# Kernel optimization log

Hardware: AMD Instinct MI355X
Metric: run time of the kernel (lower is better)

The kernel has to match this reference:

```python
"""Hybrid autoregressive decoder trunk: DEPTH layers with parallel head groups (Hymba-style).

Each layer: RMSNorm -> ONE combined input projection whose columns are partitioned into
  (a) MoBA block-sparse causal attention group (6 heads x 64, NoPE),
  (b) Mamba-2 SSD group (6 heads x 64, 2 B/C groups, state 128, causal depthwise conv on x/B/C,
      chunked scan, SiLU gate + gated RMSNorm),
  (c) multi-scale causal pooling group (4 channel groups x 64, trailing windows 2/4/8/16),
-> concatenation over head groups -> ONE output projection -> residual add,
then RMSNorm -> dense SwiGLU FFN -> residual add. A final RMSNorm closes the trunk.

Inputs: x (BATCH, SEQ, D_MODEL) float32 plus per-layer parameters stacked on a leading DEPTH axis.
Output: (BATCH, SEQ, D_MODEL).
"""
import math
import jax, jax.numpy as jnp
from jax import lax

D_MODEL = 1024
BATCH = 8
SEQ = 2048
DEPTH = 4

ATTN_HEADS = 6
ATTN_HEAD_DIM = 64
ATTN_WIDTH = ATTN_HEADS * ATTN_HEAD_DIM
MOBA_BLOCK = 256
MOBA_TOPK = 3
MOBA_QUERY_CHUNK = 64
SSD_HEADS = 6
SSD_HEAD_DIM = 64
SSD_WIDTH = SSD_HEADS * SSD_HEAD_DIM
SSD_GROUPS = 2
SSD_STATE = 128
SSD_CONV = 4
SSD_CHUNK = 128
XBC_WIDTH = SSD_WIDTH + 2 * SSD_GROUPS * SSD_STATE
POOL_WINDOWS = (2, 4, 8, 16)
POOL_GROUPS = len(POOL_WINDOWS)
POOL_GROUP_DIM = 64
POOL_WIDTH = POOL_GROUPS * POOL_GROUP_DIM
MIX_WIDTH = ATTN_WIDTH + SSD_WIDTH + POOL_WIDTH
IN_PROJ_WIDTH = 3 * ATTN_WIDTH + SSD_WIDTH + XBC_WIDTH + SSD_HEADS + POOL_WIDTH
FFN_HIDDEN = ((8 * D_MODEL // 3 + 255) // 256) * 256
NORM_EPS = 1e-6
NEG_INF = -1e30


def rmsnorm(x, g):
    xf = x.astype(jnp.float32)
    xf = xf * lax.rsqrt(jnp.mean(xf * xf, axis=-1, keepdims=True) + NORM_EPS)
    return xf.astype(x.dtype) * g


def causal_depthwise_conv(x, w, b):
    k_width, ch = w.shape
    y = lax.conv_general_dilated(
        x, w[:, None, :], window_strides=(1,), padding=[(k_width - 1, 0)],
        dimension_numbers=('NWC', 'WIO', 'NWC'), feature_group_count=ch)
    return y + b


def moba_attention(q, k, v):
    bsz, n_heads, seq, hd = q.shape
    n_blocks = -(-seq // MOBA_BLOCK)
    pad = n_blocks * MOBA_BLOCK - seq
    k_p = jnp.pad(k, ((0, 0), (0, 0), (0, pad), (0, 0)))
    v_p = jnp.pad(v, ((0, 0), (0, 0), (0, pad), (0, 0)))
    k_blocks = k_p.reshape(bsz, n_heads, n_blocks, MOBA_BLOCK, hd)
    v_blocks = v_p.reshape(bsz, n_heads, n_blocks, MOBA_BLOCK, hd)
    k_mean = jnp.mean(k_blocks, axis=3)
    n_sel = min(MOBA_TOPK, n_blocks)
    scale = hd ** -0.5
    b_idx = jnp.arange(bsz)[:, None, None, None]
    h_idx = jnp.arange(n_heads)[None, :, None, None]
    block_ids = jnp.arange(n_blocks)

    def query_chunk(c):
        q0 = c * MOBA_QUERY_CHUNK
        qc = lax.dynamic_slice_in_dim(q, q0, MOBA_QUERY_CHUNK, axis=2)
        blk = q0 // MOBA_BLOCK
        gate = jnp.einsum('bhqd,bhnd->bhqn', qc, k_mean).astype(jnp.float32)
        gate = jnp.where(block_ids < blk, gate, NEG_INF)
        _, idx = lax.top_k(gate, n_sel)
        valid = jnp.arange(n_sel) < blk
        k_sel = k_blocks[b_idx, h_idx, idx]
        v_sel = v_blocks[b_idx, h_idx, idx]
        s_sel = jnp.einsum('bhqd,bhqnkd->bhqnk', qc, k_sel).astype(jnp.float32) * scale
        s_sel = jnp.where(valid[:, None], s_sel, NEG_INF)
        s_sel = s_sel.reshape(bsz, n_heads, MOBA_QUERY_CHUNK, n_sel * MOBA_BLOCK)
        k_own = lax.dynamic_index_in_dim(k_blocks, blk, axis=2, keepdims=False)
        v_own = lax.dynamic_index_in_dim(v_blocks, blk, axis=2, keepdims=False)
        s_own = jnp.einsum('bhqd,bhkd->bhqk', qc, k_own).astype(jnp.float32) * scale
        q_pos = q0 + jnp.arange(MOBA_QUERY_CHUNK)
        k_pos = blk * MOBA_BLOCK + jnp.arange(MOBA_BLOCK)
        s_own = jnp.where(k_pos[None, :] <= q_pos[:, None], s_own, NEG_INF)
        p = jax.nn.softmax(jnp.concatenate([s_sel, s_own], axis=-1), axis=-1).astype(v.dtype)
        p_sel = p[..., :n_sel * MOBA_BLOCK].reshape(bsz, n_heads, MOBA_QUERY_CHUNK, n_sel, MOBA_BLOCK)
        p_own = p[..., n_sel * MOBA_BLOCK:]
        return (jnp.einsum('bhqnk,bhqnkd->bhqd', p_sel, v_sel)
                + jnp.einsum('bhqk,bhkd->bhqd', p_own, v_own))

    out = lax.map(query_chunk, jnp.arange(seq // MOBA_QUERY_CHUNK))
    return out.transpose(1, 0, 3, 2, 4).reshape(bsz, seq, n_heads * hd)


def ssd_mixer(xbc, z, dt_raw, conv_w, conv_b, dt_bias, a_log, d_skip, norm_w):
    bsz, seq, _ = xbc.shape
    n_chunks = seq // SSD_CHUNK
    rep = SSD_HEADS // SSD_GROUPS
    xbc = jax.nn.silu(causal_depthwise_conv(xbc, conv_w, conv_b)).astype(jnp.float32)
    xs, b_in, c_in = jnp.split(xbc, [SSD_WIDTH, SSD_WIDTH + SSD_GROUPS * SSD_STATE], axis=-1)
    x_h = xs.reshape(bsz, seq, SSD_HEADS, SSD_HEAD_DIM)
    b_h = jnp.repeat(b_in.reshape(bsz, seq, SSD_GROUPS, SSD_STATE), rep, axis=2)
    c_h = jnp.repeat(c_in.reshape(bsz, seq, SSD_GROUPS, SSD_STATE), rep, axis=2)
    dt = jax.nn.softplus(dt_raw.astype(jnp.float32) + dt_bias.astype(jnp.float32))
    a = -jnp.exp(a_log.astype(jnp.float32))

    def chunks(t):
        return t.reshape((bsz, n_chunks, SSD_CHUNK) + t.shape[2:])

    xdt = chunks(x_h * dt[..., None])
    b_c, c_c = chunks(b_h), chunks(c_h)
    a_cum = jnp.cumsum(chunks(dt * a).transpose(0, 3, 1, 2), axis=-1)
    causal = jnp.tril(jnp.ones((SSD_CHUNK, SSD_CHUNK), dtype=bool))
    decay = jnp.exp(jnp.where(causal, a_cum[..., :, None] - a_cum[..., None, :], -jnp.inf))
    y_diag = jnp.einsum('bclhn,bcshn,bhcls,bcshp->bclhp', c_c, b_c, decay, xdt)
    decay_to_end = jnp.exp(a_cum[..., -1:] - a_cum)
    states = jnp.einsum('bclhn,bhcl,bclhp->bchpn', b_c, decay_to_end, xdt)
    chunk_decay = jnp.exp(a_cum[..., -1])

    def step(h, inp):
        st, d = inp
        return h * d[..., None, None] + st, h

    _, prev = lax.scan(step, jnp.zeros_like(states[:, 0]),
                       (states.transpose(1, 0, 2, 3, 4), chunk_decay.transpose(2, 0, 1)))
    prev = prev.transpose(1, 0, 2, 3, 4)
    y_off = jnp.einsum('bclhn,bchpn,bhcl->bclhp', c_c, prev, jnp.exp(a_cum))
    y = (y_diag + y_off).reshape(bsz, seq, SSD_HEADS, SSD_HEAD_DIM) + x_h * d_skip.astype(jnp.float32)[:, None]
    y = y.reshape(bsz, seq, SSD_WIDTH) * jax.nn.silu(z.astype(jnp.float32))
    yg = y.reshape(bsz, seq, SSD_GROUPS, SSD_WIDTH // SSD_GROUPS)
    yg = yg * lax.rsqrt(jnp.mean(yg * yg, axis=-1, keepdims=True) + NORM_EPS)
    return (yg.reshape(bsz, seq, SSD_WIDTH) * norm_w.astype(jnp.float32)).astype(z.dtype)


def pool_mixer(p, pool_w, pool_scale):
    bsz, seq, _ = p.shape
    pg = p.astype(jnp.float32).reshape(bsz, seq, POOL_GROUPS, POOL_GROUP_DIM)
    csum = jnp.concatenate([jnp.zeros_like(pg[:, :1]), jnp.cumsum(pg, axis=1)], axis=1)
    t = jnp.arange(seq)[:, None]
    win = jnp.asarray(POOL_WINDOWS, dtype=jnp.int32)[None, :]
    start = jnp.maximum(t + 1 - win, 0)
    lower = csum[:, start, jnp.arange(POOL_GROUPS)[None, :], :]
    count = jnp.minimum(t + 1, win).astype(jnp.float32)
    mean = (csum[:, 1:] - lower) / count[None, :, :, None]
    mixed = jnp.einsum('bsgc,gcd->bsgd', mean - pg, pool_w.astype(jnp.float32))
    return (mixed.reshape(bsz, seq, POOL_WIDTH) * pool_scale.astype(jnp.float32)).astype(p.dtype)


def hybrid_layer(x, norm_mix, w_in, conv_w, conv_b, dt_bias, a_log, d_skip, ssd_norm,
                 pool_w, pool_scale, w_out, norm_ffn, w_gate_up, w_down):
    bsz, seq, _ = x.shape
    h = rmsnorm(x, norm_mix)
    u = h @ w_in
    sizes = (ATTN_WIDTH, ATTN_WIDTH, ATTN_WIDTH, SSD_WIDTH, XBC_WIDTH, SSD_HEADS, POOL_WIDTH)
    offsets = []
    acc = 0
    for s in sizes[:-1]:
        acc += s
        offsets.append(acc)
    q, k, v, z, xbc, dt_raw, p_in = jnp.split(u, offsets, axis=-1)

    def heads(t):
        return t.reshape(bsz, seq, ATTN_HEADS, ATTN_HEAD_DIM).transpose(0, 2, 1, 3)

    y_attn = moba_attention(heads(q), heads(k), heads(v))
    y_ssd = ssd_mixer(xbc, z, dt_raw, conv_w, conv_b, dt_bias, a_log, d_skip, ssd_norm)
    y_pool = pool_mixer(p_in, pool_w, pool_scale)
    x = x + jnp.concatenate([y_attn, y_ssd, y_pool], axis=-1) @ w_out
    h = rmsnorm(x, norm_ffn)
    gate, up = jnp.split(h @ w_gate_up, 2, axis=-1)
    return x + (jax.nn.silu(gate) * up) @ w_down


def setup_inputs(seed: int = 0) -> dict:
    key = jax.random.key(seed)
    ks = jax.random.split(key, 16)
    nrm = jax.random.normal
    dt0 = jnp.exp(jax.random.uniform(ks[5], (DEPTH, SSD_HEADS), minval=math.log(1e-3), maxval=math.log(1e-1)))
    return {
        'x': nrm(ks[0], (BATCH, SEQ, D_MODEL), jnp.float32),
        'norm_mix': 1.0 + 0.05 * nrm(ks[1], (DEPTH, D_MODEL), jnp.float32),
        'w_in': nrm(ks[2], (DEPTH, D_MODEL, IN_PROJ_WIDTH), jnp.float32) * D_MODEL ** -0.5,
        'conv_w': nrm(ks[3], (DEPTH, SSD_CONV, XBC_WIDTH), jnp.float32) * SSD_CONV ** -0.5,
        'conv_b': 0.02 * nrm(ks[4], (DEPTH, XBC_WIDTH), jnp.float32),
        'dt_bias': dt0 + jnp.log(-jnp.expm1(-dt0)),
        'a_log': jnp.log(jax.random.uniform(ks[6], (DEPTH, SSD_HEADS), minval=1.0, maxval=16.0)),
        'd_skip': 1.0 + 0.1 * nrm(ks[7], (DEPTH, SSD_HEADS), jnp.float32),
        'ssd_norm': 1.0 + 0.05 * nrm(ks[8], (DEPTH, SSD_WIDTH), jnp.float32),
        'pool_w': nrm(ks[9], (DEPTH, POOL_GROUPS, POOL_GROUP_DIM, POOL_GROUP_DIM), jnp.float32) * POOL_GROUP_DIM ** -0.5,
        'pool_scale': 1.0 + 0.1 * nrm(ks[10], (DEPTH, POOL_WIDTH), jnp.float32),
        'w_out': nrm(ks[11], (DEPTH, MIX_WIDTH, D_MODEL), jnp.float32) * MIX_WIDTH ** -0.5,
        'norm_ffn': 1.0 + 0.05 * nrm(ks[12], (DEPTH, D_MODEL), jnp.float32),
        'w_gate_up': nrm(ks[13], (DEPTH, D_MODEL, 2 * FFN_HIDDEN), jnp.float32) * D_MODEL ** -0.5,
        'w_down': nrm(ks[14], (DEPTH, FFN_HIDDEN, D_MODEL), jnp.float32) * FFN_HIDDEN ** -0.5,
        'norm_final': 1.0 + 0.05 * nrm(ks[15], (D_MODEL,), jnp.float32),
    }


def reference(x, norm_mix, w_in, conv_w, conv_b, dt_bias, a_log, d_skip, ssd_norm,
              pool_w, pool_scale, w_out, norm_ffn, w_gate_up, w_down, norm_final):
    for l in range(DEPTH):
        x = hybrid_layer(x, norm_mix[l], w_in[l], conv_w[l], conv_b[l], dt_bias[l], a_log[l],
                         d_skip[l], ssd_norm[l], pool_w[l], pool_scale[l], w_out[l],
                         norm_ffn[l], w_gate_up[l], w_down[l])
    return rmsnorm(x, norm_final)
```

## Files before the change

### kernel.hip

```cpp
#include <hip/hip_runtime.h>
#include <hip/hip_cooperative_groups.h>
#include <cstdio>
#include <cstdint>
namespace cg = cooperative_groups;
#ifndef EPI_REP
#define EPI_REP 0
#endif
namespace pg8 {
#define PG8_LAS __attribute__((address_space(3)))
typedef unsigned short bf16_t;
typedef short bf16x8 __attribute__((ext_vector_type(8)));
typedef float f32x4 __attribute__((ext_vector_type(4)));
typedef unsigned u32x4 __attribute__((ext_vector_type(4)));
constexpr int BM = 256, BK = 64, HALF = 128, HTB = HALF * BK * 2  , STAGE_BYTES = 8 * HTB, NXCD = 8, WGM = 8;

__host__ __device__ __forceinline__ int lds_byte(int r, int c) { const int st = (r >> 4) * 2 + (c >> 5), rr = r & 15, cc = c & 31, ob = rr * 64 + cc * 2; return st * 1024 + (ob ^ (((ob >> 9) & 1) << 5)); }
__host__ __device__ __forceinline__ void stage_rc(int b, int& R, int& C) { const int st = b / 1024, sb = b % 1024, swz = sb ^ (((sb >> 9) & 1) << 5); R = (st >> 1) * 16 + swz / 64; C = (st & 1) * 32 + (swz % 64) / 2; }
__host__ __device__ __forceinline__ int perm32(int rho) { const int n = rho >> 4, i = rho & 15; return 8 * (i >> 2) + 4 * n + (i & 3); }

struct Unit { int pm, pn; };
struct Gemm { const bf16_t* A; const bf16_t* Bt; int M, N, K; };

struct StaticOrder {
    int nM, nN, nwg, G, c;
// ... 233 lines not shown
constexpr int UQ = 0, UK = 384, UV = 768, UZ = 1152, UXS = 1536, UP = 2432;
constexpr int XBC = 896;
constexpr float EPS = 1e-6f;
constexpr size_t MiB = 1u << 20;
constexpr size_t WS_CTL = 0;
constexpr size_t WS_WIN = 1 * MiB, WS_WOUT = 23 * MiB, WS_WGU = 31 * MiB, WS_WD = 75 * MiB;
constexpr size_t WS_DTW = 97 * MiB, WS_PWT = WS_DTW + 128 * 1024, WS_KM = WS_DTW + 256 * 1024, WS_CD = WS_DTW + 512 * 1024;
constexpr size_t WS_DT = 98 * MiB, WS_H = 99 * MiB, WS_U = 131 * MiB, WS_ST = 219 * MiB, WS_PREV = 243 * MiB, WS_RS = 255 * MiB, WS_XB = 266 * MiB, WS_END = 298 * MiB;
constexpr int LDS_BYTES = 147456;
#ifndef NAIVE_ATTN
#define NAIVE_ATTN 0
#endif
#ifndef NAIVE_SSD
#define NAIVE_SSD 0
#endif
#ifndef NAIVE_POOL
#define NAIVE_POOL 0
#endif
#ifndef DUP_S
#define DUP_S 0
#endif
#ifndef SYNC_REP
#define SYNC_REP 1
#endif
#ifndef DUP_MIX
#define DUP_MIX 0
#endif
constexpr int NPH = 7;
constexpr int N_PHASES = 2 + DEPTH * NPH;

__device__ __forceinline__ float bf2f(unsigned short u) { return __builtin_bit_cast(float, (unsigned)u << 16); }
__device__ __forceinline__ unsigned f2bf(float f) { unsigned u = __builtin_bit_cast(unsigned, f); return (u + 0x7fffu + ((u >> 16) & 1u)) >> 16; }
__device__ __forceinline__ unsigned pk2(float lo, float hi) { return f2bf(lo) | (f2bf(hi) << 16); }
#define SWZ_XOR(v, m) __builtin_bit_cast(float, __builtin_amdgcn_ds_swizzle(__builtin_bit_cast(int, (v)), ((m) << 10) | 0x1f))
__device__ __forceinline__ float half_sum(float v) { v += SWZ_XOR(v, 1); v += SWZ_XOR(v, 2); v += SWZ_XOR(v, 4); v += SWZ_XOR(v, 8); v += SWZ_XOR(v, 16); return v; }
__device__ __forceinline__ float wave_sum(float v) {
    v = half_sum(v);
    return __builtin_bit_cast(float, __builtin_amdgcn_readlane(__builtin_bit_cast(int, v), 0)) + __builtin_bit_cast(float, __builtin_amdgcn_readlane(__builtin_bit_cast(int, v), 32));
}
__device__ __forceinline__ float wave_max(float v) {
    v = fmaxf(v, SWZ_XOR(v, 1)); v = fmaxf(v, SWZ_XOR(v, 2)); v = fmaxf(v, SWZ_XOR(v, 4)); v = fmaxf(v, SWZ_XOR(v, 8)); v = fmaxf(v, SWZ_XOR(v, 16));
    return fmaxf(__builtin_bit_cast(float, __builtin_amdgcn_readlane(__builtin_bit_cast(int, v), 0)), __builtin_bit_cast(float, __builtin_amdgcn_readlane(__builtin_bit_cast(int, v), 32)));
}
__device__ __forceinline__ float silu(float g) { return g / (1.f + __expf(-g)); }

struct Params { const float* in[16]; float* out; unsigned char* ws; int ph_lo, ph_hi; };
enum { I_X = 0, I_NMIX, I_WIN, I_CONVW, I_CONVB, I_DTB, I_ALOG, I_DSKIP, I_SSDN, I_POOLW, I_POOLS, I_WOUT, I_NFFN, I_WGU, I_WD, I_NFIN };

typedef float f32x2v __attribute__((ext_vector_type(2)));
__device__ __forceinline__ void transpose_item(const float* W, int srcN, int c0, int ncols, const float* gk, int k0, bf16* WT, int dstK, int n0, LAS float* scr, int lane) {
    const int cq = lane & 31, kr = lane >> 5;
    if (c0 >= 0) {
        const float* src = W + (size_t)(k0 + kr) * srcN + c0 + 2 * cq;
#pragma unroll 16
        for (int i = 0; i < 32; ++i) { f32x2v v = {0.f, 0.f};
            if (2 * cq < ncols) v = *(const f32x2v*)(src + (size_t)(2 * i) * srcN);
            scr[(2 * i + kr) * 65 + 2 * cq] = v.x; scr[(2 * i + kr) * 65 + 2 * cq + 1] = v.y; }
    }
    asm volatile("s_waitcnt lgkmcnt(0)" ::: "memory");
    const int c = lane & 7;
    f32x4 g0 = {1.f, 1.f, 1.f, 1.f}, g1 = g0;
    if (gk) { g0 = *(const f32x4*)(gk + k0 + 8 * c); g1 = *(const f32x4*)(gk + k0 + 8 * c + 4); }
#pragma unroll
    for (int j = 0; j < 8; ++j) { const int n = (lane >> 3) + 8 * j; const LAS float* s = scr + (8 * c) * 65 + n;
        v4u o = {0u, 0u, 0u, 0u};
        if (c0 >= 0) { o.x = pk2(s[0 * 65] * g0.x, s[1 * 65] * g0.y); o.y = pk2(s[2 * 65] * g0.z, s[3 * 65] * g0.w); o.z = pk2(s[4 * 65] * g1.x, s[5 * 65] * g1.y); o.w = pk2(s[6 * 65] * g1.z, s[7 * 65] * g1.w); }
        *(v4u*)(WT + (size_t)(n0 + n) * dstK + k0 + 8 * c) = o; }
    asm volatile("s_waitcnt lgkmcnt(0)" ::: "memory");
}
__device__ __forceinline__ void phase_prologue(const Params& P, LAS unsigned char* lds, int bid, int G, int tid, int wid, int lane) {
    LAS float* scr = (LAS float*)lds + wid * (64 * 65);
    const int gw = bid * 8 + wid, nw = G * 8;
    for (int it = gw; it < DEPTH * 3072; it += nw) {
        const int l = it / 3072; int r = it % 3072;
        if (r < 704) { const int nb = r >> 4, kb = r & 15, n0 = nb * 64; const int c0 = nb < 38 ? n0 : (nb < 42 ? n0 + 6 : (nb == 42 ? 2432 : -1));
            transpose_item(P.in[I_WIN] + (size_t)l * D * INW, INW, c0, nb == 42 ? 6 : 64, P.in[I_NMIX] + l * D, kb * 64, (bf16*)(P.ws + WS_WIN) + (size_t)l * NIN * D, D, n0, scr, lane); }
        else if (r < 960) { r -= 704; const int nb = r >> 4, kb = r & 15;
            transpose_item(P.in[I_WOUT] + (size_t)l * D * D, D, nb * 64, 64, nullptr, kb * 64, (bf16*)(P.ws + WS_WOUT) + (size_t)l * D * D, D, nb * 64, scr, lane); }
        else if (r < 2368) { r -= 960; const int nb = r >> 4, kb = r & 15, n0 = nb * 64, pn = n0 >> 8, rr = n0 & 255; const int c0 = rr < 128 ? 128 * pn + rr : FF + 128 * pn + (rr - 128);
            transpose_item(P.in[I_WGU] + (size_t)l * D * NGU, NGU, c0, 64, P.in[I_NFFN] + l * D, kb * 64, (bf16*)(P.ws + WS_WGU) + (size_t)l * NGU * D, D, n0, scr, lane); }
        else { r -= 2368; const int nb = r / 44, kb = r % 44;
            transpose_item(P.in[I_WD] + (size_t)l * FF * D, D, nb * 64, 64, nullptr, kb * 64, (bf16*)(P.ws + WS_WD) + (size_t)l * D * FF, FF, nb * 64, scr, lane); }
    }
    const int gt = bid * 512 + tid, nt = G * 512;
    { bf16* XB = (bf16*)(P.ws + WS_XB); float* RS = (float*)(P.ws + WS_RS);
      for (int row = bid * 8 + wid; row < T; row += G * 8) {
          const float* xr = P.in[I_X] + (size_t)row * D + 4 * lane; float s = 0.f;
          v2u* o8 = (v2u*)(XB + (size_t)row * D + 4 * lane);
#pragma unroll
          for (int j = 0; j < 4; ++j) { const f32x4 v = *(const f32x4*)(xr + 256 * j); s += (v.x * v.x + v.y * v.y) + (v.z * v.z + v.w * v.w); v2u o; o.x = pk2(v.x, v.y); o.y = pk2(v.z, v.w); o8[64 * j] = o; }
          s = wave_sum(s);
          if (lane < 16) RS[(size_t)row * 16 + lane] = lane == 0 ? s : 0.f;
      } }
    bf16* pwt = (bf16*)(P.ws + WS_PWT);
    for (int i = gt; i < DEPTH * 4 * 64 * 64; i += nt) { const int lg = i >> 12, d = (i >> 6) & 63, c = i & 63; pwt[i] = (bf16)f2bf(P.in[I_POOLW][(lg * 64 + c) * 64 + d]); }
}

__device__ __forceinline__ void phase_norm(const Params& P, int l, int mode, int bid, int G, int wid, int lane) {
    const bf16* XB = (const bf16*)(P.ws + WS_XB); const float* g = P.in[I_NFIN];
    f32x4 gv[4];
#pragma unroll
    for (int j = 0; j < 4; ++j) gv[j] = *(const f32x4*)(g + 4 * lane + 256 * j);
    for (int row = bid * 8 + wid; row < T; row += G * 8) {
        const v2u* xr = (const v2u*)(XB + (size_t)row * D + 4 * lane);
        f32x4 v[4]; float s = 0.f;
#pragma unroll
        for (int j = 0; j < 4; ++j) { const v2u q = xr[64 * j]; v[j] = (f32x4){bf2f(q.x & 0xffff), bf2f(q.x >> 16), bf2f(q.y & 0xffff), bf2f(q.y >> 16)}; s += (v[j].x * v[j].x + v[j].y * v[j].y) + (v[j].z * v[j].z + v[j].w * v[j].w); }
        const float rstd = rsqrtf(wave_sum(s) * (1.f / D) + EPS);
#pragma unroll
        for (int j = 0; j < 4; ++j) *(f32x4*)(P.out + (size_t)row * D + 4 * lane + 256 * j) = (v[j] * rstd) * gv[j];
    }
}
typedef float f32x16 __attribute__((ext_vector_type(16)));
typedef short s16x8 __attribute__((ext_vector_type(8)));
typedef short s16x4 __attribute__((ext_vector_type(4)));
typedef short v4i16_t __attribute__((ext_vector_type(4)));
#define MFMA32(a, b, c) __builtin_amdgcn_mfma_f32_32x32x16_bf16((a), (b), (c), 0, 0, 0)
__device__ __forceinline__ s16x4 lds_tr(LAS const unsigned char* p) { return __builtin_bit_cast(s16x4, __builtin_amdgcn_ds_read_tr16_b64_v4i16((LAS v4i16_t*)p)); }
__device__ __forceinline__ float xhalf_sum(float v) { float a = v, b = v; asm volatile("s_nop 1\n\tv_permlane32_swap_b32 %0, %1" : "+v"(a), "+v"(b)); return a + b; }
__device__ __forceinline__ float xhalf_max(float v) { float a = v, b = v; asm volatile("s_nop 1\n\tv_permlane32_swap_b32 %0, %1" : "+v"(a), "+v"(b)); return fmaxf(a, b); }
typedef float f32x2_t __attribute__((ext_vector_type(2)));
typedef __bf16 bf16x2_t __attribute__((ext_vector_type(2)));
__device__ __forceinline__ unsigned cvtpk(float lo, float hi) { const f32x2_t v = {lo, hi}; const bf16x2_t b = __builtin_convertvector(v, bf16x2_t); return __builtin_bit_cast(unsigned, b); }
constexpr int AT_KS = 144;
constexpr int AT_BLK = 256 * AT_KS;
constexpr int AT_K0 = 0, AT_V0 = AT_BLK, AT_KM = 2 * AT_BLK, AT_PART = AT_KM + 8 * 64 * 4;
__device__ __forceinline__ void attn_unit(const Params& P, int b, int h, int blk, LAS unsigned char* lds, int tid, int wid, int lane) {
    const bf16* U = (const bf16*)(P.ws + WS_U); bf16* MIX = (bf16*)(P.ws + WS_H);
    const int r = lane & 31, hh = lane >> 5;
    const size_t row0 = (size_t)b * SEQ;
    LAS float* KM = (LAS float*)(lds + AT_KM);
    const int ldrow = tid >> 3, ldch = tid & 7;
    const bf16* kvbase = U + (row0 + ldrow) * NIN + UK + h * 64 + ldch * 8;
    const int ldoff = ldrow * AT_KS + ldch * 16;
    auto blk_key0 = [&](int i) { return i == 0 ? blk * 256 : (i - 1) * 256; };
    v4u kreg[4], vreg[4];
#define AT_LOAD(i) do { const bf16* p_ = kvbase + (size_t)blk_key0(i) * NIN; _Pragma("unroll") for (int j_ = 0; j_ < 4; ++j_) { kreg[j_] = *(const v4u*)(p_ + (size_t)(64 * j_) * NIN); vreg[j_] = *(const v4u*)(p_ + (size_t)(64 * j_) * NIN + 384); } } while (0)
#define AT_STORE() do { _Pragma("unroll") for (int j_ = 0; j_ < 4; ++j_) { *(LAS v4u*)(lds + AT_K0 + 64 * j_ * AT_KS + ldoff) = kreg[j_]; *(LAS v4u*)(lds + AT_V0 + 64 * j_ * AT_KS + ldoff) = vreg[j_]; } } while (0)
    AT_LOAD(0);
    __syncthreads();
    if (blk >= 4) {
        LAS float* part = (LAS float*)(lds + AT_PART);
        const int d2 = tid & 31, kg = tid >> 5;
        for (int j = 0; j < blk; ++j) {
            const unsigned* kp = (const unsigned*)(U + (row0 + j * 256 + kg * 16) * NIN + UK + h * 64) + d2;
            float s0 = 0.f, s1 = 0.f;
#pragma unroll
            for (int i = 0; i < 16; ++i) { const unsigned w = kp[(size_t)i * (NIN / 2)]; s0 += bf2f(w & 0xffff); s1 += bf2f(w >> 16); }
            part[(j * 16 + kg) * 64 + 2 * d2] = s0; part[(j * 16 + kg) * 64 + 2 * d2 + 1] = s1;
        }
        __syncthreads();
        if (tid < blk * 64) { const int j = tid >> 6, d = tid & 63; float s = 0.f;
#pragma unroll
            for (int k = 0; k < 16; ++k) s += part[(j * 16 + k) * 64 + d];
            KM[j * 64 + d] = s * (1.f / 256.f); }
    }
    AT_STORE();
    __syncthreads();
    const int qrow = blk * 256 + wid * 32 + r;
    s16x8 qf[4];
    { const v4u* qp = (const v4u*)(U + (row0 + qrow) * NIN + UQ + h * 64 + 8 * hh);
#pragma unroll
      for (int s = 0; s < 4; ++s) qf[s] = __builtin_bit_cast(s16x8, qp[2 * s]); }
    unsigned sel = (1u << blk) - 1u;
    if (blk >= 4) {
        float gate[8];
#pragma unroll
        for (int j = 0; j < 8; ++j) gate[j] = -3e38f;
#pragma unroll
        for (int j = 0; j < 7; ++j) if (j < blk) { float g = 0.f;
#pragma unroll
            for (int s = 0; s < 4; ++s) {
                const f32x4 k0 = *(LAS const f32x4*)(KM + j * 64 + 16 * s + 8 * hh), k1 = *(LAS const f32x4*)(KM + j * 64 + 16 * s + 8 * hh + 4);
                g += bf2f((unsigned short)qf[s][0]) * k0.x + bf2f((unsigned short)qf[s][1]) * k0.y + bf2f((unsigned short)qf[s][2]) * k0.z + bf2f((unsigned short)qf[s][3]) * k0.w
                   + bf2f((unsigned short)qf[s][4]) * k1.x + bf2f((unsigned short)qf[s][5]) * k1.y + bf2f((unsigned short)qf[s][6]) * k1.z + bf2f((unsigned short)qf[s][7]) * k1.w; }
            gate[j] = xhalf_sum(g); }
        sel = 0u;
#pragma unroll
        for (int t = 0; t < 3; ++t) { int best = 0; float bv = -3.4e38f;
#pragma unroll
            for (int j = 0; j < 8; ++j) { const bool ok = !((sel >> j) & 1u) && gate[j] > bv; bv = ok ? gate[j] : bv; best = ok ? j : best; }
            sel |= 1u << best; }
    }
    f32x16 o0, o1;
#pragma unroll
    for (int i = 0; i < 16; ++i) { o0[i] = 0.f; o1[i] = 0.f; }
    float m = -1e30f, lsum = 0.f;
    const float SC = 0.125f * 1.44269504088896f;
    const int i16 = lane & 15, b16 = (lane >> 4) & 1;
    const int troff = (i16 >> 2) * AT_KS + (16 * b16) * 2 + 8 * (i16 & 3);
    const int qpos = 32 * wid + r;
    for (int bi = 0; bi <= blk; ++bi) {
        if (bi < blk) AT_LOAD(bi + 1);
        const int jpast = bi - 1;
        const bool lane_on = (bi == 0) || ((sel >> jpast) & 1u);
        const bool need_blk = (bi == 0) || (__builtin_amdgcn_ballot_w64(lane_on) != 0ull);
        if (need_blk) {
            const int nt = bi == 0 ? ((32 * wid + 31) >> 6) + 1 : 4;
            for (int kt = 0; kt < nt; ++kt) {
                LAS const unsigned char* Kt = lds + AT_K0 + kt * 64 * AT_KS; LAS const unsigned char* Vt = lds + AT_V0 + kt * 64 * AT_KS;
                f32x16 sA, sB;
#pragma unroll
                for (int e = 0; e < 16; ++e) { sA[e] = 0.f; sB[e] = 0.f; }
#pragma unroll
                for (int s = 0; s < 4; ++s) {
                    const s16x8 ka = *(LAS const s16x8*)(Kt + r * AT_KS + 32 * s + 16 * hh);
                    const s16x8 kb = *(LAS const s16x8*)(Kt + (32 + r) * AT_KS + 32 * s + 16 * hh);
                    sA = MFMA32(ka, qf[s], sA); sB = MFMA32(kb, qf[s], sB);
                }
                if (bi == 0 && kt == nt - 1) {
#pragma unroll
                    for (int e = 0; e < 16; ++e) { const int kr = (e & 3) + 8 * (e >> 2) + 4 * hh;
                        if (64 * kt + kr > qpos) sA[e] = -3e38f; if (64 * kt + 32 + kr > qpos) sB[e] = -3e38f; }
                }
                float mx = fmaxf(sA[0], sB[0]);
#pragma unroll
                for (int e = 1; e < 16; ++e) mx = fmaxf(mx, fmaxf(sA[e], sB[e]));
                mx = lane_on ? mx * SC : -1e30f;
                mx = xhalf_max(mx);
                const float mn = fmaxf(m, mx);
                const float nb = lane_on ? -mn : -3e38f;
                if (__builtin_amdgcn_ballot_w64(mn > m) != 0ull) {
                    const float alpha = __builtin_amdgcn_exp2f(m - mn);
                    lsum *= alpha;
#pragma unroll
                    for (int e = 0; e < 16; ++e) { o0[e] *= alpha; o1[e] *= alpha; }
                    m = mn;
                }
                float ps = 0.f;
#pragma unroll
                for (int e = 0; e < 16; ++e) { sA[e] = __builtin_amdgcn_exp2f(__builtin_fmaf(sA[e], SC, nb)); sB[e] = __builtin_amdgcn_exp2f(__builtin_fmaf(sB[e], SC, nb)); ps += sA[e] + sB[e]; }
                lsum += ps;
#pragma unroll
                for (int sub = 0; sub < 2; ++sub)
#pragma unroll
                    for (int s2 = 0; s2 < 2; ++s2) {
                        s16x8 pb;
#pragma unroll
                        for (int jj = 0; jj < 8; jj += 2) { const float x0 = sub ? sB[8 * s2 + jj] : sA[8 * s2 + jj], x1 = sub ? sB[8 * s2 + jj + 1] : sA[8 * s2 + jj + 1];
                            const unsigned w = cvtpk(x0, x1); pb[jj] = (short)(w & 0xffff); pb[jj + 1] = (short)(w >> 16); }
                        const int klo = 32 * sub + 16 * s2 + 4 * hh;
#pragma unroll
                        for (int db = 0; db < 2; ++db) {
                            const s16x4 lo = lds_tr(Vt + klo * AT_KS + troff + 64 * db), hi = lds_tr(Vt + (klo + 8) * AT_KS + troff + 64 * db);
                            const s16x8 va = __builtin_shufflevector(lo, hi, 0, 1, 2, 3, 4, 5, 6, 7);
                            if (db == 0) o0 = MFMA32(va, pb, o0); else o1 = MFMA32(va, pb, o1);
                        }
                    }
            }
        }
        if (bi < blk) { __syncthreads(); AT_STORE(); __syncthreads(); }
    }
#undef AT_LOAD
#undef AT_STORE
    const float inv = 1.f / xhalf_sum(lsum);
    bf16* orow = MIX + (row0 + qrow) * D + h * 64 + 4 * hh;
#pragma unroll
    for (int g = 0; g < 4; ++g) {
        v2u w0, w1;
        w0.x = pk2(o0[4 * g] * inv, o0[4 * g + 1] * inv); w0.y = pk2(o0[4 * g + 2] * inv, o0[4 * g + 3] * inv);
        w1.x = pk2(o1[4 * g] * inv, o1[4 * g + 1] * inv); w1.y = pk2(o1[4 * g + 2] * inv, o1[4 * g + 3] * inv);
        *(v2u*)(orow + 8 * g) = w0; *(v2u*)(orow + 32 + 8 * g) = w1;
    }
}
constexpr int SX_S = 400, SB_S = 272;
constexpr int S_X = 0, S_B = 51200, S_C = 86016, S_PREV = 120832, S_DT = 138240, S_AC = S_DT + 1536, S_DA = S_AC + 1536;
__device__ __forceinline__ int crow16(int i, int hh) { return (i & 3) + 8 * (i >> 2) + 4 * hh; }
template <bool PHASE_A>
__device__ __forceinline__ void ssd_stage(const Params& P, int l, int b, int c, int g, LAS unsigned char* lds, int tid) {
    const bf16* U = (const bf16*)(P.ws + WS_U); const float* DT = (const float*)(P.ws + WS_DT);
    const float* alog = P.in[I_ALOG]; const float* convw = P.in[I_CONVW]; const float* convb = P.in[I_CONVB];
    asm volatile("" : "+s"(alog), "+s"(convw), "+s"(convb));
    const size_t row0 = (size_t)b * SEQ + c * 128;
    LAS float* dts = (LAS float*)(lds + S_DT); LAS float* acs = (LAS float*)(lds + S_AC); LAS float* das = (LAS float*)(lds + S_DA);
    const int cc = tid & 63, tg = tid >> 6;
    const bool conv_on = cc < (PHASE_A ? 40 : 56);
    const int ch = cc < 24 ? g * 192 + cc * 8 : (cc < 40 ? 384 + g * 128 + (cc - 24) * 8 : 640 + g * 128 + (cc - 40) * 8);
    v4u rows[19];
    if (conv_on) {
        const bf16* src = U + (row0 + tg * 16) * NIN + UXS + ch;
        const bool has_prev = !(c == 0 && tg == 0);
#pragma unroll
        for (int k = 0; k < 3; ++k) { rows[k] = (v4u){0u, 0u, 0u, 0u}; if (has_prev) rows[k] = *(const v4u*)(src - (size_t)(3 - k) * NIN); }
#pragma unroll
        for (int t = 0; t < 16; ++t) rows[3 + t] = *(const v4u*)(src + (size_t)t * NIN);
    }
    if (tid < 384) { const int hh3 = tid >> 7, li = tid & 127, h = 3 * g + hh3; const float dt = DT[(row0 + li) * 8 + h]; dts[tid] = dt; das[tid] = dt * -__expf(alog[l * 6 + h]); }
    __syncthreads();
    if (tid < 384) {
        const int hh3 = tid >> 7, li = tid & 127; float s = 0.f;
#pragma unroll
        for (int q = 0; q < 32; ++q) { const f32x4 v = *(LAS const f32x4*)(das + hh3 * 128 + 4 * q);
            s += (4 * q <= li ? v.x : 0.f); s += (4 * q + 1 <= li ? v.y : 0.f); s += (4 * q + 2 <= li ? v.z : 0.f); s += (4 * q + 3 <= li ? v.w : 0.f); }
        acs[tid] = s; }
    __syncthreads();
    if (conv_on) {
        const float* cw = convw + (size_t)l * 4 * XBC + ch; const float* cb = convb + (size_t)l * XBC + ch;
        float w[4][8], bias[8];
#pragma unroll
        for (int k = 0; k < 4; ++k) { const f32x4 a = *(const f32x4*)(cw + k * XBC), d = *(const f32x4*)(cw + k * XBC + 4);
            w[k][0] = a.x; w[k][1] = a.y; w[k][2] = a.z; w[k][3] = a.w; w[k][4] = d.x; w[k][5] = d.y; w[k][6] = d.z; w[k][7] = d.w; }
        { const f32x4 a = *(const f32x4*)cb, d = *(const f32x4*)(cb + 4); bias[0] = a.x; bias[1] = a.y; bias[2] = a.z; bias[3] = a.w; bias[4] = d.x; bias[5] = d.y; bias[6] = d.z; bias[7] = d.w; }
// ... 235 lines not shown

__device__ __forceinline__ void xcd_barrier(const XcdBarrier& b, const bool leader) {
    asm volatile("s_waitcnt vmcnt(0)" ::: "memory");
    __syncthreads();
    if (leader) {
        unsigned* bar = b.bar;
        __builtin_amdgcn_s_waitcnt(0);
        unsigned nloc = b.st[0], nx = b.st[1];
        if (nloc == 0u) { xcd_barrier_complete(bar, b.x, nloc, nx); b.st[0] = nloc; b.st[1] = nx; }
        const unsigned old = xb_add(&bar[XB_XSUB(b.x)], 1u);
        const unsigned gen = old / nloc;
        if (old + 1u == (gen + 1u) * nloc) {
            __builtin_amdgcn_fence(__ATOMIC_RELEASE, "agent");
            asm volatile("s_waitcnt vmcnt(0)" ::: "memory");
            const unsigned og = xb_add(&bar[XB_TOP], 1u);
            const unsigned tg = og / nx;
            if (og + 1u == (tg + 1u) * nx) xb_add(&bar[XB_TOPGEN], 1u);
            else XB_SPIN(xb_ld(&bar[XB_TOPGEN]) == tg, bar);
            __builtin_amdgcn_fence(__ATOMIC_ACQUIRE, "agent");
            xb_add(&bar[XB_XGEN(b.x)], 1u);
            asm volatile("s_waitcnt vmcnt(0)" ::: "memory");
        } else {
            XB_SPIN(xb_ld(&bar[XB_XGEN(b.x)]) == gen, bar);
            __builtin_amdgcn_fence(__ATOMIC_ACQUIRE, "agent");
            asm volatile("s_waitcnt vmcnt(0)" ::: "memory");
        }
    }
    __syncthreads();
}
constexpr int BAR_LDS_OFF = LDS_BYTES - 16;
constexpr size_t WS_BAR = 65536;
__device__ __forceinline__ bool is_leader(int wid0) { int lane; asm volatile("v_mbcnt_lo_u32_b32 %0, -1, 0\n\tv_mbcnt_hi_u32_b32 %0, -1, %0" : "=v"(lane)); return wid0 == 0 && lane == 0; }
__device__ __forceinline__ void grid_sync(unsigned char* ws, LAS unsigned char* lds, int wid0) {
    XcdBarrier b; b.bar = (unsigned*)(ws + WS_BAR); b.x = xb_xcc_id(); b.st = (volatile LAS unsigned*)(lds + BAR_LDS_OFF);
    xcd_barrier(b, is_leader(wid0));
}
template <int PH> __device__ __forceinline__ void run_phase(const Params& P0, LAS unsigned char* lds, const int wid0) {
    Params P = P0; asm volatile("" : "+s"(P.ws), "+s"(P.out));
#pragma unroll
    for (int i = 0; i < 16; ++i) asm volatile("" : "+s"(P.in[i]));
    int lane_; asm volatile("v_mbcnt_lo_u32_b32 %0, -1, 0\n\tv_mbcnt_hi_u32_b32 %0, -1, %0" : "=v"(lane_));
    int wid_ = wid0; asm volatile("" : "+s"(wid_));
    const int tid = wid_ * 64 + lane_;
    int bid = blockIdx.x, G = gridDim.x; asm volatile("" : "+s"(bid), "+s"(G));
    const int lane = lane_, wid = wid_;
    if constexpr (PH == 0) phase_prologue(P, lds, bid, G, tid, wid, lane);
    else if constexpr (PH == N_PHASES - 1) phase_norm(P, 0, 2, bid, G, wid, lane);
    else {
        constexpr int l = (PH - 1) / NPH, s = (PH - 1) % NPH;
        float* RS = (float*)(P.ws + WS_RS);
        if constexpr (s == 0) { pg8::Gemm g{(const pg8::bf16_t*)(P.ws + WS_XB), (const pg8::bf16_t*)(P.ws + WS_WIN) + (size_t)l * NIN * D, T, NIN, D};
            pg8::StaticOrder S; S.init(T, NIN, G, bid); const int fm = pg8::stage_rstd(RS + (size_t)(2 * l) * T * 16, lds, S, tid);
            pg8::EpiStoreBf16 E{(pg8::bf16_t*)(P.ws + WS_U), NIN, RS + (size_t)(2 * l) * T * 16, (float*)(P.ws + WS_DT), P.in[I_DTB] + l * 6, (const LAS float*)(lds + pg8::RSTD_LDS_OFF), fm};
            pg8::gemm_phase<pg8::EpiStoreBf16, pg8::StaticOrder, true, true>(lds, g, S, E, tid); }
        else if constexpr (s == 1) {
            if (G == 256) {
                for (int k = 0; k < 2 * (1 + (DUP_MIX & 1)); ++k) { const int u = (k & 1) == 0 ? bid : 383 - bid;
                    if ((k & 1) == 1 && bid >= 128) continue;
                    int t2 = tid; asm volatile("" : "+v"(t2));
                    attn_unit(P, (u % 48) / 6, (u % 48) % 6, 7 - u / 48, lds, t2, wid, t2 & 63); }
            } else for (int u = bid; u < 384; u += G) attn_unit(P, (u % 48) / 6, (u % 48) % 6, 7 - u / 48, lds, tid, wid, lane);
            { unsigned* qctr = (unsigned*)(P.ws + WS_CTL) + 64 * (l + 1);
              volatile LAS unsigned* qslot = (volatile LAS unsigned*)(lds + BAR_LDS_OFF + 8);
              for (;;) {
                  __syncthreads();
                  if (tid == 0) *qslot = __hip_atomic_fetch_add(qctr, 1u, __ATOMIC_RELAXED, __HIP_MEMORY_SCOPE_AGENT);
                  __syncthreads();
                  const int q = (int)*qslot;
                  if (q >= 240 + 256) break;
                  int t2 = tid; asm volatile("" : "+v"(t2));
                  if (q < 240) { const int bb = q / 30, rem = q % 30; ssd_unit_a(P, l, bb, rem >> 1, rem & 1, lds, t2, wid, t2 & 63); }
                  else pool_unit(P, l, q - 240, lds, t2, wid, t2 & 63);
              } }
        }
        else if constexpr (s == 2) ssd_scan(P, bid, G, tid);
        else if constexpr (s == 3) { for (int u = bid; u < 256; u += G) { int t2 = tid; asm volatile("" : "+v"(t2)); ssd_unit_b(P, l, u >> 5, (u >> 1) & 15, u & 1, lds, t2, wid, t2 & 63); } }
        else if constexpr (s == 4) { pg8::Gemm g{(const pg8::bf16_t*)(P.ws + WS_H), (const pg8::bf16_t*)(P.ws + WS_WOUT) + (size_t)l * D * D, T, D, D};
            pg8::StaticOrder S; S.init(T, D, G, bid); pg8::EpiResidual<l == 0> E{P.in[I_X], D, (pg8::bf16_t*)(P.ws + WS_XB), RS + (size_t)(2 * l + 1) * T * 16};
            pg8::gemm_phase<pg8::EpiResidual<l == 0>, pg8::StaticOrder, true, true>(lds, g, S, E, tid); }
        else if constexpr (s == 5) { pg8::Gemm g{(const pg8::bf16_t*)(P.ws + WS_XB), (const pg8::bf16_t*)(P.ws + WS_WGU) + (size_t)l * NGU * D, T, NGU, D};
            pg8::StaticOrder S; S.init(T, NGU, G, bid); const int fm = pg8::stage_rstd(RS + (size_t)(2 * l + 1) * T * 16, lds, S, tid);
            pg8::EpiSwiGLU E{(pg8::bf16_t*)(P.ws + WS_U), FF, RS + (size_t)(2 * l + 1) * T * 16, (const LAS float*)(lds + pg8::RSTD_LDS_OFF), fm};
            pg8::gemm_phase<pg8::EpiSwiGLU, pg8::StaticOrder, true, true>(lds, g, S, E, tid); }
        else { pg8::Gemm g{(const pg8::bf16_t*)(P.ws + WS_U), (const pg8::bf16_t*)(P.ws + WS_WD) + (size_t)l * D * FF, T, D, FF};
            pg8::StaticOrder S; S.init(T, D, G, bid); pg8::EpiResidual<false> E{nullptr, D, (pg8::bf16_t*)(P.ws + WS_XB), RS + (size_t)(2 * l + 2) * T * 16};
            pg8::gemm_phase<pg8::EpiResidual<false>, pg8::StaticOrder, true, true>(lds, g, S, E, tid); }
    }
}
template <int PH> __device__ __forceinline__ void run_all(const Params& P0, LAS unsigned char* lds, const int wid0, const int lo, const int hi) {
    if constexpr (PH < N_PHASES) {
        if (PH >= lo && PH < hi) { run_phase<PH>(P0, lds, wid0);
#if DUP_S
            if constexpr (PH >= 1 && PH < N_PHASES - 1 && ((DUP_S >> ((PH - 1) % NPH)) & 1)) { __syncthreads(); run_phase<PH>(P0, lds, wid0); }
            if constexpr (PH == 0 && ((DUP_S >> 30) & 1)) { __syncthreads(); run_phase<PH>(P0, lds, wid0); }
#endif
            if (PH + 1 < hi) {
#pragma unroll
                for (int rep = 0; rep < SYNC_REP; ++rep) grid_sync(P0.ws, lds, wid0); } }
        run_all<PH + 1>(P0, lds, wid0, lo, hi);
    }
}
__global__ void __launch_bounds__(512, 2) mega(Params P0) {
    extern __shared__ __attribute__((aligned(16))) unsigned char lds_raw[];
    LAS unsigned char* lds = (LAS unsigned char*)lds_raw;
    const int wid0 = __builtin_amdgcn_readfirstlane(threadIdx.x >> 6);
    { const bool leader = is_leader(wid0);
      if (leader) { ((volatile LAS unsigned*)(lds + BAR_LDS_OFF))[0] = 0u; ((volatile LAS unsigned*)(lds + BAR_LDS_OFF))[1] = 0u; }
      __syncthreads();
      if (P0.ph_hi - P0.ph_lo > 1) (void)xcd_barrier_post((unsigned*)(P0.ws + WS_BAR), (volatile LAS unsigned*)(lds + BAR_LDS_OFF), leader); }
    run_all<0>(P0, lds, wid0, P0.ph_lo, P0.ph_hi);
}

#ifndef ONE_LAUNCH
#define ONE_LAUNCH 1
#endif
extern "C" void kernel_launch(void* const* d_in, const int* in_sizes, int n_in, void* d_out, int out_size, void* d_ws, size_t ws_size, hipStream_t stream) {
    static int grid = 0;
    if (grid == 0) {
        if (n_in != 16 || out_size != T * D || ws_size < WS_END) { fprintf(stderr, "kernel_launch: unexpected shapes n_in %d out %d ws %zu\n", n_in, out_size, ws_size); grid = -1; return; }
        int dev = 0, cus = 0, per_cu = 0;
        hipGetDevice(&dev); hipDeviceGetAttribute(&cus, hipDeviceAttributeMultiprocessorCount, dev);
        if (hipFuncSetAttribute((const void*)mega, hipFuncAttributeMaxDynamicSharedMemorySize, LDS_BYTES) != hipSuccess) { fprintf(stderr, "kernel_launch: hipFuncSetAttribute failed\n"); grid = -1; return; }
        hipOccupancyMaxActiveBlocksPerMultiprocessor(&per_cu, (const void*)mega, 512, LDS_BYTES);
        if (per_cu < 1) { fprintf(stderr, "kernel_launch: occupancy query says %d\n", per_cu); per_cu = 1; }
        (void)hipGetLastError();
        grid = cus * per_cu;
    }
    if (grid < 0) return;
    if (hipMemsetAsync((char*)d_ws + WS_CTL, 0, 131072, stream) != hipSuccess) { fprintf(stderr, "kernel_launch: memset failed\n"); return; }
    Params p{};
    for (int i = 0; i < 16; ++i) p.in[i] = (const float*)d_in[i];
    p.out = (float*)d_out; p.ws = (unsigned char*)d_ws;
#if ONE_LAUNCH
    p.ph_lo = 0; p.ph_hi = N_PHASES;
    void* args[] = {&p};
    hipError_t e = hipLaunchCooperativeKernel((const void*)mega, dim3(grid), dim3(512), args, LDS_BYTES, stream);
// ... 6 lines not shown
```

Baseline: 2.432 ms.

## Defer weight conversion into GEMM tail slack and unify mixer work queue

Only layer 0's weights are now converted to bf16 in the prologue. Later layers' weights are transposed and converted by workgroups left idle at the tail of the in-projection and gate/up GEMM phases. The attention units are folded into the same atomic work queue as the SSD and pooling units, replacing the fixed bid-based assignment. The MoBA key-mean computation is rewritten with vectorized loads and wave reductions, and the QK MFMA for the next key tile is software-pipelined. The aim is to hide prologue cost and balance load, at the risk of extra register pressure and changed scheduling.

```diff
diff --git a/kernel.hip b/kernel.hip
--- a/kernel.hip
+++ b/kernel.hip
@@ -309,7 +309,7 @@
     const int cq = lane & 31, kr = lane >> 5;
     if (c0 >= 0) {
         const float* src = W + (size_t)(k0 + kr) * srcN + c0 + 2 * cq;
-#pragma unroll 16
+#pragma unroll
         for (int i = 0; i < 32; ++i) { f32x2v v = {0.f, 0.f};
             if (2 * cq < ncols) v = *(const f32x2v*)(src + (size_t)(2 * i) * srcN);
             scr[(2 * i + kr) * 65 + 2 * cq] = v.x; scr[(2 * i + kr) * 65 + 2 * cq + 1] = v.y; }
@@ -325,20 +325,26 @@
         *(v4u*)(WT + (size_t)(n0 + n) * dstK + k0 + 8 * c) = o; }
     asm volatile("s_waitcnt lgkmcnt(0)" ::: "memory");
 }
+__device__ __forceinline__ void convert_item(const Params& P, int l, int r, LAS float* scr, int lane) {
+    if (r < 704) { const int nb = r >> 4, kb = r & 15, n0 = nb * 64; const int c0 = nb < 38 ? n0 : (nb < 42 ? n0 + 6 : (nb == 42 ? 2432 : -1));
+        transpose_item(P.in[I_WIN] + (size_t)l * D * INW, INW, c0, nb == 42 ? 6 : 64, P.in[I_NMIX] + l * D, kb * 64, (bf16*)(P.ws + WS_WIN) + (size_t)l * NIN * D, D, n0, scr, lane); }
+    else if (r < 960) { r -= 704; const int nb = r >> 4, kb = r & 15;
+        transpose_item(P.in[I_WOUT] + (size_t)l * D * D, D, nb * 64, 64, nullptr, kb * 64, (bf16*)(P.ws + WS_WOUT) + (size_t)l * D * D, D, nb * 64, scr, lane); }
+    else if (r < 2368) { r -= 960; const int nb = r >> 4, kb = r & 15, n0 = nb * 64, pn = n0 >> 8, rr = n0 & 255; const int c0 = rr < 128 ? 128 * pn + rr : FF + 128 * pn + (rr - 128);
+        transpose_item(P.in[I_WGU] + (size_t)l * D * NGU, NGU, c0, 64, P.in[I_NFFN] + l * D, kb * 64, (bf16*)(P.ws + WS_WGU) + (size_t)l * NGU * D, D, n0, scr, lane); }
+    else { r -= 2368; const int nb = r / 44, kb = r % 44;
+        transpose_item(P.in[I_WD] + (size_t)l * FF * D, D, nb * 64, 64, nullptr, kb * 64, (bf16*)(P.ws + WS_WD) + (size_t)l * D * FF, FF, nb * 64, scr, lane); }
+}
+__device__ __forceinline__ void convert_in_slack(const Params& P, LAS unsigned char* lds, int l, int it0, int it1, int nwg, int bid, int G, int wid, int lane) {
+    const int first_light = nwg % G, n_parts = first_light ? G - first_light : G, part = first_light ? bid - first_light : bid;
+    if (part < 0) return;
+    LAS float* scr = (LAS float*)lds + wid * (64 * 65);
+    for (int it = it0 + part * 8 + wid; it < it1; it += n_parts * 8) convert_item(P, l, it, scr, lane);
+}
 __device__ __forceinline__ void phase_prologue(const Params& P, LAS unsigned char* lds, int bid, int G, int tid, int wid, int lane) {
     LAS float* scr = (LAS float*)lds + wid * (64 * 65);
     const int gw = bid * 8 + wid, nw = G * 8;
-    for (int it = gw; it < DEPTH * 3072; it += nw) {
-        const int l = it / 3072; int r = it % 3072;
-        if (r < 704) { const int nb = r >> 4, kb = r & 15, n0 = nb * 64; const int c0 = nb < 38 ? n0 : (nb < 42 ? n0 + 6 : (nb == 42 ? 2432 : -1));
-            transpose_item(P.in[I_WIN] + (size_t)l * D * INW, INW, c0, nb == 42 ? 6 : 64, P.in[I_NMIX] + l * D, kb * 64, (bf16*)(P.ws + WS_WIN) + (size_t)l * NIN * D, D, n0, scr, lane); }
-        else if (r < 960) { r -= 704; const int nb = r >> 4, kb = r & 15;
-            transpose_item(P.in[I_WOUT] + (size_t)l * D * D, D, nb * 64, 64, nullptr, kb * 64, (bf16*)(P.ws + WS_WOUT) + (size_t)l * D * D, D, nb * 64, scr, lane); }
-        else if (r < 2368) { r -= 960; const int nb = r >> 4, kb = r & 15, n0 = nb * 64, pn = n0 >> 8, rr = n0 & 255; const int c0 = rr < 128 ? 128 * pn + rr : FF + 128 * pn + (rr - 128);
-            transpose_item(P.in[I_WGU] + (size_t)l * D * NGU, NGU, c0, 64, P.in[I_NFFN] + l * D, kb * 64, (bf16*)(P.ws + WS_WGU) + (size_t)l * NGU * D, D, n0, scr, lane); }
-        else { r -= 2368; const int nb = r / 44, kb = r % 44;
-            transpose_item(P.in[I_WD] + (size_t)l * FF * D, D, nb * 64, 64, nullptr, kb * 64, (bf16*)(P.ws + WS_WD) + (size_t)l * D * FF, FF, nb * 64, scr, lane); }
-    }
+    for (int it = gw; it < 3072; it += nw) convert_item(P, 0, it, scr, lane);
     const int gt = bid * 512 + tid, nt = G * 512;
     { bf16* XB = (bf16*)(P.ws + WS_XB); float* RS = (float*)(P.ws + WS_RS);
       for (int row = bid * 8 + wid; row < T; row += G * 8) {
@@ -398,19 +404,38 @@
     __syncthreads();
     if (blk >= 4) {
         LAS float* part = (LAS float*)(lds + AT_PART);
-        const int d2 = tid & 31, kg = tid >> 5;
-        for (int j = 0; j < blk; ++j) {
-            const unsigned* kp = (const unsigned*)(U + (row0 + j * 256 + kg * 16) * NIN + UK + h * 64) + d2;
-            float s0 = 0.f, s1 = 0.f;
-#pragma unroll
-            for (int i = 0; i < 16; ++i) { const unsigned w = kp[(size_t)i * (NIN / 2)]; s0 += bf2f(w & 0xffff); s1 += bf2f(w >> 16); }
-            part[(j * 16 + kg) * 64 + 2 * d2] = s0; part[(j * 16 + kg) * 64 + 2 * d2 + 1] = s1;
+        const int c8 = tid & 7, rg = tid >> 3;
+        const bf16* kb = U + (row0 + rg * 4) * NIN + UK + h * 64 + c8 * 8;
+#pragma unroll
+        for (int ps = 0; ps < 2; ++ps) {
+            v4u kq[4][4];
+#pragma unroll
+            for (int jj = 0; jj < 4; ++jj) { const int j = 4 * ps + jj;
+#pragma unroll
+                for (int i = 0; i < 4; ++i) { kq[jj][i] = (v4u){0u, 0u, 0u, 0u}; if (j < blk) kq[jj][i] = *(const v4u*)(kb + (size_t)(j * 256 + i) * NIN); } }
+#pragma unroll
+            for (int jj = 0; jj < 4; ++jj) { const int j = 4 * ps + jj;
+                if (j < 7) {
+                    float sm[8];
+#pragma unroll
+                    for (int e = 0; e < 8; ++e) sm[e] = 0.f;
+#pragma unroll
+                    for (int i = 0; i < 4; ++i) { const v4u q = kq[jj][i];
+                        sm[0] += bf2f(q.x & 0xffff); sm[1] += bf2f(q.x >> 16); sm[2] += bf2f(q.y & 0xffff); sm[3] += bf2f(q.y >> 16);
+                        sm[4] += bf2f(q.z & 0xffff); sm[5] += bf2f(q.z >> 16); sm[6] += bf2f(q.w & 0xffff); sm[7] += bf2f(q.w >> 16); }
+#pragma unroll
+                    for (int e = 0; e < 8; ++e) {
+                        float v = sm[e];
+                        v += SWZ_XOR(v, 8); v += SWZ_XOR(v, 16); v = xhalf_sum(v);
+                        sm[e] = v; }
+                    if (lane < 8 && j < blk) { *(LAS f32x4*)(part + (j * 8 + wid) * 64 + c8 * 8) = (f32x4){sm[0], sm[1], sm[2], sm[3]}; *(LAS f32x4*)(part + (j * 8 + wid) * 64 + c8 * 8 + 4) = (f32x4){sm[4], sm[5], sm[6], sm[7]}; }
+                } }
         }
         __syncthreads();
-        if (tid < blk * 64) { const int j = tid >> 6, d = tid & 63; float s = 0.f;
-#pragma unroll
-            for (int k = 0; k < 16; ++k) s += part[(j * 16 + k) * 64 + d];
-            KM[j * 64 + d] = s * (1.f / 256.f); }
+        if (tid < blk * 64) { const int j = tid >> 6, d = tid & 63; float sacc = 0.f;
+#pragma unroll
+            for (int k = 0; k < 8; ++k) sacc += part[(j * 8 + k) * 64 + d];
+            KM[j * 64 + d] = sacc * (1.f / 256.f); }
     }
     AT_STORE();
     __syncthreads();
@@ -454,17 +479,17 @@
         const bool need_blk = (bi == 0) || (__builtin_amdgcn_ballot_w64(lane_on) != 0ull);
         if (need_blk) {
             const int nt = bi == 0 ? ((32 * wid + 31) >> 6) + 1 : 4;
+#define AT_QK(dA, dB, ktile) do { LAS const unsigned char* Kt_ = lds + AT_K0 + (ktile) * 64 * AT_KS; \
+                _Pragma("unroll") for (int e_ = 0; e_ < 16; ++e_) { dA[e_] = 0.f; dB[e_] = 0.f; } \
+                _Pragma("unroll") for (int s_ = 0; s_ < 4; ++s_) { \
+                    const s16x8 ka_ = *(LAS const s16x8*)(Kt_ + r * AT_KS + 32 * s_ + 16 * hh); \
+                    const s16x8 kb_ = *(LAS const s16x8*)(Kt_ + (32 + r) * AT_KS + 32 * s_ + 16 * hh); \
+                    dA = MFMA32(ka_, qf[s_], dA); dB = MFMA32(kb_, qf[s_], dB); } } while (0)
+            f32x16 sA, sB, nA, nB;
+            AT_QK(sA, sB, 0);
             for (int kt = 0; kt < nt; ++kt) {
-                LAS const unsigned char* Kt = lds + AT_K0 + kt * 64 * AT_KS; LAS const unsigned char* Vt = lds + AT_V0 + kt * 64 * AT_KS;
-                f32x16 sA, sB;
-#pragma unroll
-                for (int e = 0; e < 16; ++e) { sA[e] = 0.f; sB[e] = 0.f; }
-#pragma unroll
-                for (int s = 0; s < 4; ++s) {
-                    const s16x8 ka = *(LAS const s16x8*)(Kt + r * AT_KS + 32 * s + 16 * hh);
-                    const s16x8 kb = *(LAS const s16x8*)(Kt + (32 + r) * AT_KS + 32 * s + 16 * hh);
-                    sA = MFMA32(ka, qf[s], sA); sB = MFMA32(kb, qf[s], sB);
-                }
+                LAS const unsigned char* Vt = lds + AT_V0 + kt * 64 * AT_KS;
+                if (kt + 1 < nt) AT_QK(nA, nB, kt + 1);
                 if (bi == 0 && kt == nt - 1) {
 #pragma unroll
                     for (int e = 0; e < 16; ++e) { const int kr = (e & 3) + 8 * (e >> 2) + 4 * hh;
@@ -504,7 +529,9 @@
                             if (db == 0) o0 = MFMA32(va, pb, o0); else o1 = MFMA32(va, pb, o1);
                         }
                     }
+                sA = nA; sB = nB;
             }
+#undef AT_QK
         }
         if (bi < blk) { __syncthreads(); AT_STORE(); __syncthreads(); }
     }
@@ -846,25 +873,22 @@
         if constexpr (s == 0) { pg8::Gemm g{(const pg8::bf16_t*)(P.ws + WS_XB), (const pg8::bf16_t*)(P.ws + WS_WIN) + (size_t)l * NIN * D, T, NIN, D};
             pg8::StaticOrder S; S.init(T, NIN, G, bid); const int fm = pg8::stage_rstd(RS + (size_t)(2 * l) * T * 16, lds, S, tid);
             pg8::EpiStoreBf16 E{(pg8::bf16_t*)(P.ws + WS_U), NIN, RS + (size_t)(2 * l) * T * 16, (float*)(P.ws + WS_DT), P.in[I_DTB] + l * 6, (const LAS float*)(lds + pg8::RSTD_LDS_OFF), fm};
-            pg8::gemm_phase<pg8::EpiStoreBf16, pg8::StaticOrder, true, true>(lds, g, S, E, tid); }
+            pg8::gemm_phase<pg8::EpiStoreBf16, pg8::StaticOrder, true, true>(lds, g, S, E, tid);
+            if constexpr (l + 1 < DEPTH) convert_in_slack(P, lds, l + 1, 0, 960, (T / 256) * (NIN / 256), bid, G, wid, lane); }
         else if constexpr (s == 1) {
-            if (G == 256) {
-                for (int k = 0; k < 2 * (1 + (DUP_MIX & 1)); ++k) { const int u = (k & 1) == 0 ? bid : 383 - bid;
-                    if ((k & 1) == 1 && bid >= 128) continue;
-                    int t2 = tid; asm volatile("" : "+v"(t2));
-                    attn_unit(P, (u % 48) / 6, (u % 48) % 6, 7 - u / 48, lds, t2, wid, t2 & 63); }
-            } else for (int u = bid; u < 384; u += G) attn_unit(P, (u % 48) / 6, (u % 48) % 6, 7 - u / 48, lds, tid, wid, lane);
             { unsigned* qctr = (unsigned*)(P.ws + WS_CTL) + 64 * (l + 1);
               volatile LAS unsigned* qslot = (volatile LAS unsigned*)(lds + BAR_LDS_OFF + 8);
               for (;;) {
                   __syncthreads();
                   if (tid == 0) *qslot = __hip_atomic_fetch_add(qctr, 1u, __ATOMIC_RELAXED, __HIP_MEMORY_SCOPE_AGENT);
                   __syncthreads();
-                  const int q = (int)*qslot;
-                  if (q >= 240 + 256) break;
+                  int q = (int)*qslot;
+                  if (q >= 384 * (1 + (DUP_MIX & 1)) + 240 + 256) break;
                   int t2 = tid; asm volatile("" : "+v"(t2));
-                  if (q < 240) { const int bb = q / 30, rem = q % 30; ssd_unit_a(P, l, bb, rem >> 1, rem & 1, lds, t2, wid, t2 & 63); }
-                  else pool_unit(P, l, q - 240, lds, t2, wid, t2 & 63);
+                  if (q < 384 * (1 + (DUP_MIX & 1))) { const int u = q % 384; attn_unit(P, (u % 48) / 6, (u % 48) % 6, 7 - u / 48, lds, t2, wid, t2 & 63); }
+                  else { q -= 384 * (1 + (DUP_MIX & 1));
+                      if (q < 240) { const int bb = q / 30, rem = q % 30; ssd_unit_a(P, l, bb, rem >> 1, rem & 1, lds, t2, wid, t2 & 63); }
+                      else pool_unit(P, l, q - 240, lds, t2, wid, t2 & 63); }
               } }
         }
         else if constexpr (s == 2) ssd_scan(P, bid, G, tid);
@@ -875,7 +899,8 @@
         else if constexpr (s == 5) { pg8::Gemm g{(const pg8::bf16_t*)(P.ws + WS_XB), (const pg8::bf16_t*)(P.ws + WS_WGU) + (size_t)l * NGU * D, T, NGU, D};
             pg8::StaticOrder S; S.init(T, NGU, G, bid); const int fm = pg8::stage_rstd(RS + (size_t)(2 * l + 1) * T * 16, lds, S, tid);
             pg8::EpiSwiGLU E{(pg8::bf16_t*)(P.ws + WS_U), FF, RS + (size_t)(2 * l + 1) * T * 16, (const LAS float*)(lds + pg8::RSTD_LDS_OFF), fm};
-            pg8::gemm_phase<pg8::EpiSwiGLU, pg8::StaticOrder, true, true>(lds, g, S, E, tid); }
+            pg8::gemm_phase<pg8::EpiSwiGLU, pg8::StaticOrder, true, true>(lds, g, S, E, tid);
+            if constexpr (l + 1 < DEPTH) convert_in_slack(P, lds, l + 1, 960, 3072, (T / 256) * (NGU / 256), bid, G, wid, lane); }
         else { pg8::Gemm g{(const pg8::bf16_t*)(P.ws + WS_U), (const pg8::bf16_t*)(P.ws + WS_WD) + (size_t)l * D * FF, T, D, FF};
             pg8::StaticOrder S; S.init(T, D, G, bid); pg8::EpiResidual<false> E{nullptr, D, (pg8::bf16_t*)(P.ws + WS_XB), RS + (size_t)(2 * l + 2) * T * 16};
             pg8::gemm_phase<pg8::EpiResidual<false>, pg8::StaticOrder, true, true>(lds, g, S, E, tid); }
```

New measurement: 2.431 ms. No clear change (-0.0%).
